# Performance work log

Measured on AMD Instinct MI355X. Metric: run time of the kernel, lower is better.

## Reference

```python
"""One inference step of a hybrid decoder trunk (1 layer) for a prompt group and a sample group
sharing the same weights.

Layer (pre-RMSNorm, plain residual adds):
  xn = RMSNorm(h)
  z  = xn @ w_in  (single combined projection; columns partitioned among head groups)
      [ q (8x128) | k (8x128) | v (8x128) | g (1024) | u (1024) | vg (1024) ]
  retention head group (8 heads): rotary q/k, multi-scale decay gamma_h = 1 - 2^(-5-h),
      chunkwise-recurrent form (chunk 128), per-head RMS group norm, swish(g) gate -> 1024 ch
  chunk spatial-gating head group (8 groups x 128 ch): u*(W_s[g] vn + b[g]) inside 128-aligned chunks,
      W_s masked lower-triangular (diagonal included), vn = LayerNorm(gelu(vg)) -> 1024 ch
  h = h + concat(ret, gmlp) @ w_o
  ConvFFN: a = RMSNorm(h) @ w_up (2*D_FF), causal depthwise conv width 3 over positions,
      split -> silu(gate) * up -> @ w_down ; h = h + ffn
  per-layer embedding: h = h + (p[i] @ w_ple_proj) * sigmoid(RMSNorm(h) @ w_ple_gate)
Final RMSNorm.

Inputs:
  x_prompt (BATCH, SEQ, D_MODEL), x_sample (DEC_BATCH, DEC_SEQ, D_MODEL)
  p_prompt (DEPTH, BATCH, SEQ, 256), p_sample (DEPTH, DEC_BATCH, DEC_SEQ, 256)
  state_ret  (DEPTH, DEC_BATCH, RET_HEADS, RET_DK, RET_DV)  retention recurrent matrix state
  state_conv (DEPTH, DEC_BATCH, CONV_W-1, 2*D_FF)          last 2 up-projected rows of the ConvFFN
  weights with leading DEPTH axis, g_final (D_MODEL,)
Outputs (tuple):
  y_prompt          (BATCH, SEQ, D_MODEL)
  y_sample          (DEC_BATCH, DEC_SEQ, D_MODEL)
  ret_state_prompt  (DEPTH, BATCH, RET_HEADS, RET_DK, RET_DV)
  conv_state_prompt (DEPTH, BATCH, CONV_W-1, 2*D_FF)
  ret_state_sample  (DEPTH, DEC_BATCH, RET_HEADS, RET_DK, RET_DV)
  conv_state_sample (DEPTH, DEC_BATCH, CONV_W-1, 2*D_FF)
  gm_v_sample       (DEPTH, DEC_BATCH, DEC_SEQ, GM_WIDTH)  normalised v rows of the new chunk
"""
import math
import jax, jax.numpy as jnp
from jax import lax

D_MODEL = 2048
BATCH = 4
SEQ = 2048
DEPTH = 1
DEC_BATCH = 128
DEC_SEQ = 1
PAST_LEN = 16384

RET_HEADS = 8
RET_DK = 128
RET_DV = 128
RET_QK = RET_HEADS * RET_DK
RET_WIDTH = RET_HEADS * RET_DV
RET_CHUNK = 128
GM_GROUPS = 8
GM_GROUP_DIM = 128
GM_WIDTH = GM_GROUPS * GM_GROUP_DIM
GM_CHUNK = 128
MIX_WIDTH = RET_WIDTH + GM_WIDTH
IN_COLS = 2 * RET_QK + 2 * RET_WIDTH + 2 * GM_WIDTH
D_FF = 5632
CONV_W = 3
PLE_DIM = 256
ROPE_THETA = 10000.0
EPS = 1e-6


_SPLITS = [RET_QK, 2 * RET_QK, 2 * RET_QK + RET_WIDTH, 2 * RET_QK + 2 * RET_WIDTH,
           2 * RET_QK + 2 * RET_WIDTH + GM_WIDTH]


def _rmsnorm(x, g):
    x32 = x.astype(jnp.float32)
    y = x32 * lax.rsqrt(jnp.mean(x32 * x32, axis=-1, keepdims=True) + EPS)
    return (y * g.astype(jnp.float32)).astype(x.dtype)


def _layernorm(x, g, b):
    x32 = x.astype(jnp.float32)
    mu = jnp.mean(x32, axis=-1, keepdims=True)
    xc = x32 - mu
    y = xc * lax.rsqrt(jnp.mean(xc * xc, axis=-1, keepdims=True) + EPS)
    return (y * g.astype(jnp.float32) + b.astype(jnp.float32)).astype(x.dtype)


def _rope(x, pos):
    dh = x.shape[-1]
    half = dh // 2
    inv = ROPE_THETA ** (-jnp.arange(0, dh, 2, dtype=jnp.float32) / dh)
    ang = pos.astype(jnp.float32)[:, None] * inv[None, :]
    cos = jnp.cos(ang)[None, :, None, :]
    sin = jnp.sin(ang)[None, :, None, :]
    x1, x2 = x[..., :half], x[..., half:]
    return jnp.concatenate([x1 * cos - x2 * sin, x2 * cos + x1 * sin], axis=-1)


def _ret_chunk_len(L):
    if L % RET_CHUNK == 0:
        return RET_CHUNK
    if L < RET_CHUNK:
        return L
    return math.gcd(L, RET_CHUNK)


def _retention(q, k, v, S0):
    """Chunkwise-recurrent retention, exactly equal to S_t = gamma S_{t-1} + k_t v_t^T, o_t = q_t S_t.
    q, k: (B, L, H, DK) f32; v: (B, L, H, DV) f32; S0: (B, H, DK, DV) f32."""
    B, L, H, _ = q.shape
    c = _ret_chunk_len(L)
    n = L // c
    log_g = jnp.log1p(-jnp.exp2(-5.0 - jnp.arange(H, dtype=jnp.float32)))
    idx = jnp.arange(c, dtype=jnp.float32)
    diff = idx[:, None] - idx[None, :]
    dmask = jnp.where(diff >= 0, jnp.exp(log_g[:, None, None] * jnp.maximum(diff, 0.0)), 0.0)
    q_dec = jnp.exp(log_g[:, None] * (idx + 1.0))[..., None]
    k_dec = jnp.exp(log_g[:, None] * (c - 1.0 - idx))[..., None]
    c_dec = jnp.exp(log_g * c)[:, None, None]

    def to_chunks(t):
        return t.reshape(B, n, c, H, t.shape[-1]).transpose(1, 0, 3, 2, 4)

    def step(S, xs):
        qc, kc, vc = xs
        sc = jnp.einsum('bhid,bhjd->bhij', qc, kc) * dmask
        o = (jnp.einsum('bhij,bhje->bhie', sc, vc)
             + jnp.einsum('bhid,bhde->bhie', qc * q_dec, S))
        S = S * c_dec + jnp.einsum('bhjd,bhje->bhde', kc * k_dec, vc)
        return S, o

    S, o = lax.scan(step, S0, (to_chunks(q), to_chunks(k), to_chunks(v)))
    o = o.transpose(1, 0, 3, 2, 4).reshape(B, L, H, -1)
    return o, S


def _chunk_spatial(vn, ws, bs):
    """Per-group causal position mixing inside 128-aligned chunks.
    vn: (B, L, GM_WIDTH); ws: (G, C, C); bs: (G, C). Position within chunk = t mod C."""
    B, L, C = vn.shape
    c = L if L <= GM_CHUNK else GM_CHUNK
    Lp = -(-L // c) * c
    if Lp != L:
        vn = jnp.pad(vn, ((0, 0), (0, Lp - L), (0, 0)))
    n = Lp // c
    vr = vn.reshape(B, n, c, GM_GROUPS, GM_GROUP_DIM)
    mask = jnp.tril(jnp.ones((c, c), dtype=bool))
    wm = jnp.where(mask[None], ws[:, :c, :c], 0.0).astype(vn.dtype)
    out = jnp.einsum('gts,bnsgd->bntgd', wm, vr) + bs[:, :c].T.astype(vn.dtype)[None, None, :, :, None]
    return out.reshape(B, Lp, C)[:, :L]


def _layer(h, p, pos, S0, conv_buf, g_attn, w_in, gm_ln_g, gm_ln_b, gm_ws, gm_bs, w_o,
           g_ffn, w_up, conv_w, conv_b, w_down, g_ple, w_ple_gate, w_ple_proj):
    B, L, _ = h.shape
    dt = h.dtype
    xn = _rmsnorm(h, g_attn)
    z = xn @ w_in
    q, k, v, g, u, vg = jnp.split(z, _SPLITS, axis=-1)
    q = _rope(q.reshape(B, L, RET_HEADS, RET_DK).astype(jnp.float32), pos)
    k = _rope(k.reshape(B, L, RET_HEADS, RET_DK).astype(jnp.float32), pos) * (RET_DK ** -0.5)
    v = v.reshape(B, L, RET_HEADS, RET_DV).astype(jnp.float32)
    o, S_new = _retention(q, k, v, S0.astype(jnp.float32))
    o = o * lax.rsqrt(jnp.mean(o * o, axis=-1, keepdims=True) + EPS)
    ret_out = o.reshape(B, L, RET_WIDTH).astype(dt) * jax.nn.silu(g)
    u = jax.nn.gelu(u)
    vn = _layernorm(jax.nn.gelu(vg), gm_ln_g, gm_ln_b)
    gm_out = u * _chunk_spatial(vn, gm_ws, gm_bs)
    h = h + jnp.concatenate([ret_out, gm_out], axis=-1) @ w_o
    a = _rmsnorm(h, g_ffn) @ w_up
    a_ext = jnp.concatenate([conv_buf.astype(dt), a], axis=1)
    ac = (a_ext[:, 0:L] * conv_w[0] + a_ext[:, 1:L + 1] * conv_w[1]
          + a_ext[:, 2:L + 2] * conv_w[2] + conv_b)
    gate, up = jnp.split(ac, 2, axis=-1)
    h = h + (jax.nn.silu(gate) * up) @ w_down
    conv_new = a_ext[:, -(CONV_W - 1):]
    h = h + (p.astype(dt) @ w_ple_proj) * jax.nn.sigmoid(_rmsnorm(h, g_ple) @ w_ple_gate)
    return h, S_new, conv_new, vn


def setup_inputs(seed: int = 0) -> dict:
    key = jax.random.key(seed)
    ks = jax.random.split(key, 24)
    f32 = jnp.float32
    nrm = lambda k, shp, s: jax.random.normal(k, shp, f32) * s
    return {
        "x_prompt": nrm(ks[0], (BATCH, SEQ, D_MODEL), 1.0),
        "x_sample": nrm(ks[1], (DEC_BATCH, DEC_SEQ, D_MODEL), 1.0),
        "p_prompt": nrm(ks[2], (DEPTH, BATCH, SEQ, PLE_DIM), 1.0),
        "p_sample": nrm(ks[3], (DEPTH, DEC_BATCH, DEC_SEQ, PLE_DIM), 1.0),
        "state_ret": nrm(ks[4], (DEPTH, DEC_BATCH, RET_HEADS, RET_DK, RET_DV), 0.3),
        "state_conv": nrm(ks[5], (DEPTH, DEC_BATCH, CONV_W - 1, 2 * D_FF), 1.0),
        "g_attn": 1.0 + nrm(ks[6], (DEPTH, D_MODEL), 0.02),
        "w_in": nrm(ks[7], (DEPTH, D_MODEL, IN_COLS), D_MODEL ** -0.5),
        "gm_ln_g": 1.0 + nrm(ks[8], (DEPTH, GM_WIDTH), 0.02),
        "gm_ln_b": nrm(ks[9], (DEPTH, GM_WIDTH), 0.02),
        "gm_ws": nrm(ks[10], (DEPTH, GM_GROUPS, GM_CHUNK, GM_CHUNK), GM_CHUNK ** -0.5),
        "gm_bs": 1.0 + nrm(ks[11], (DEPTH, GM_GROUPS, GM_CHUNK), 0.02),
        "w_o": nrm(ks[12], (DEPTH, MIX_WIDTH, D_MODEL), MIX_WIDTH ** -0.5),
        "g_ffn": 1.0 + nrm(ks[13], (DEPTH, D_MODEL), 0.02),
        "w_up": nrm(ks[14], (DEPTH, D_MODEL, 2 * D_FF), D_MODEL ** -0.5),
        "conv_w": nrm(ks[15], (DEPTH, CONV_W, 2 * D_FF), CONV_W ** -0.5),
        "conv_b": nrm(ks[16], (DEPTH, 2 * D_FF), 0.02),
        "w_down": nrm(ks[17], (DEPTH, D_FF, D_MODEL), D_FF ** -0.5),
        "g_ple": 1.0 + nrm(ks[18], (DEPTH, D_MODEL), 0.02),
        "w_ple_gate": nrm(ks[19], (DEPTH, D_MODEL, D_MODEL), D_MODEL ** -0.5),
        "w_ple_proj": nrm(ks[20], (DEPTH, PLE_DIM, D_MODEL), PLE_DIM ** -0.5),
        "g_final": 1.0 + nrm(ks[21], (D_MODEL,), 0.02),
    }


def reference(x_prompt, x_sample, p_prompt, p_sample, state_ret, state_conv,
              g_attn, w_in, gm_ln_g, gm_ln_b, gm_ws, gm_bs, w_o, g_ffn, w_up, conv_w, conv_b,
              w_down, g_ple, w_ple_gate, w_ple_proj, g_final):
    Bp, Lp, _ = x_prompt.shape
    Bs, Ls, _ = x_sample.shape
    pos_p = jnp.arange(Lp, dtype=jnp.int32)
    pos_s = PAST_LEN + jnp.arange(Ls, dtype=jnp.int32)
    hp, hs = x_prompt, x_sample
    ret_p, conv_p, ret_s, conv_s, gmv_s = [], [], [], [], []
    for i in range(DEPTH):
        w = (g_attn[i], w_in[i], gm_ln_g[i], gm_ln_b[i], gm_ws[i], gm_bs[i], w_o[i],
             g_ffn[i], w_up[i], conv_w[i], conv_b[i], w_down[i], g_ple[i], w_ple_gate[i], w_ple_proj[i])
        S0p = jnp.zeros((Bp, RET_HEADS, RET_DK, RET_DV), jnp.float32)
        cb0p = jnp.zeros((Bp, CONV_W - 1, 2 * D_FF), x_prompt.dtype)
        hp, Sp, cp, _ = _layer(hp, p_prompt[i], pos_p, S0p, cb0p, *w)
        hs, Ss, cs, vs = _layer(hs, p_sample[i], pos_s, state_ret[i], state_conv[i], *w)
        ret_p.append(Sp.astype(state_ret.dtype))
        conv_p.append(cp.astype(state_conv.dtype))
        ret_s.append(Ss.astype(state_ret.dtype))
        conv_s.append(cs.astype(state_conv.dtype))
        gmv_s.append(vs)
    y_prompt = _rmsnorm(hp, g_final)
    y_sample = _rmsnorm(hs, g_final)
    return (y_prompt, y_sample, jnp.stack(ret_p), jnp.stack(conv_p),
            jnp.stack(ret_s), jnp.stack(conv_s), jnp.stack(gmv_s))
```

## Files before the change

kernel.hip:

```cpp
#include <hip/hip_runtime.h>
#include <hip/hip_cooperative_groups.h>
#include <cstdio>
#include <cstdint>
#include <cmath>
namespace cg = cooperative_groups;

#ifndef MK_N_LAUNCHES
#define MK_N_LAUNCHES 1
#endif

namespace pg8 {
#define PG8_LAS __attribute__((address_space(3)))
typedef unsigned short bf16_t;
typedef short bf16x8 __attribute__((ext_vector_type(8)));
typedef float f32x4 __attribute__((ext_vector_type(4)));
typedef unsigned u32x4 __attribute__((ext_vector_type(4)));
constexpr int BM = 256, BK = 64, HALF = 128, HTB = HALF * BK * 2  , STAGE_BYTES = 8 * HTB, NXCD = 8, WGM = 8;

__host__ __device__ __forceinline__ int lds_byte(int r, int c) { const int st = (r >> 4) * 2 + (c >> 5), rr = r & 15, cc = c & 31, ob = rr * 64 + cc * 2; return st * 1024 + (ob ^ (((ob >> 9) & 1) << 5)); }
__host__ __device__ __forceinline__ void stage_rc(int b, int& R, int& C) { const int st = b / 1024, sb = b % 1024, swz = sb ^ (((sb >> 9) & 1) << 5); R = (st >> 1) * 16 + swz / 64; C = (st & 1) * 32 + (swz % 64) / 2; }
__host__ __device__ __forceinline__ int perm32(int rho) { const int n = rho >> 4, i = rho & 15; return 8 * (i >> 2) + 4 * n + (i & 3); }

struct Unit { int pm, pn; };
struct Gemm { const bf16_t* A; const bf16_t* Bt; int M, N, K; int ld = 0; };
// ... 170 lines not shown
__device__ __forceinline__ void xcd_barrier_complete(unsigned* bar, unsigned x, unsigned& nloc, unsigned& nx) {
    const unsigned G = gridDim.x * gridDim.y * gridDim.z;
    unsigned sum, cnt, mine, sp = 0u;
    for (;;) {
        sum = 0u; cnt = 0u; mine = 0u;
#pragma unroll
        for (unsigned j = 0; j < 16; ++j) { const unsigned c = xb_ld(&bar[XB_XCNT(j)]); sum += c; cnt += (c > 0u) ? 1u : 0u; mine = (j == x) ? c : mine; }
        if (sum == G) break;
        __builtin_amdgcn_s_sleep(1);
        if ((++sp & 255u) == 0u) { if (xb_ld(&bar[XB_TMO])) break; if (sp > XB_SPIN_CAP) { atomicAdd(&bar[XB_TMO], 1u); break; } }
    }
    nloc = mine > 0u ? mine : 1u; nx = cnt > 0u ? cnt : 1u;
}

__device__ __forceinline__ void xcd_barrier(const XcdBarrier& b) {
    asm volatile("s_waitcnt vmcnt(0)" ::: "memory");
    __syncthreads();
    if (threadIdx.x == 0) {
        unsigned* bar = b.bar;
        __builtin_amdgcn_s_waitcnt(0);
        unsigned nloc = b.st[0], nx = b.st[1];
        if (nloc == 0u) { xcd_barrier_complete(bar, b.x, nloc, nx); b.st[0] = nloc; b.st[1] = nx; }
        const unsigned old = xb_add(&bar[XB_XSUB(b.x)], 1u);
        const unsigned gen = old / nloc;
        if (old + 1u == (gen + 1u) * nloc) {
            __builtin_amdgcn_fence(__ATOMIC_RELEASE, "agent");
            asm volatile("s_waitcnt vmcnt(0)" ::: "memory");
            const unsigned og = xb_add(&bar[XB_TOP], 1u);
            const unsigned tg = og / nx;
            if (og + 1u == (tg + 1u) * nx) xb_add(&bar[XB_TOPGEN], 1u);
            else XB_SPIN(xb_ld(&bar[XB_TOPGEN]) == tg, bar);
            __builtin_amdgcn_fence(__ATOMIC_ACQUIRE, "agent");
            xb_add(&bar[XB_XGEN(b.x)], 1u);
            asm volatile("s_waitcnt vmcnt(0)" ::: "memory");
        } else {
            XB_SPIN(xb_ld(&bar[XB_XGEN(b.x)]) == gen, bar);
            __builtin_amdgcn_fence(__ATOMIC_ACQUIRE, "agent");
            asm volatile("s_waitcnt vmcnt(0)" ::: "memory");
        }
    }
    __syncthreads();
}

constexpr int MP = 8192, MS = 128, MT = MP + MS, D = 2048, NIN = 6144, NUP = 11264, DFF = 5632, PLE = 256, SEQ = 2048, NH = 8;
constexpr float EPS = 1e-6f;
constexpr int NPHASE = 10;
constexpr size_t MiB = 1u << 20;
constexpr size_t WS_BAR = 0, BAR_BYTES = 16384;
constexpr size_t WS_SS1 = 64 * 1024, WS_SS2 = 128 * 1024, WS_SS3 = 192 * 1024, WS_STATS = 256 * 1024;
constexpr size_t WS_RINV = 384 * 1024;
constexpr size_t WS_ROPE = 1 * MiB, WS_ROPES = 2 * MiB;
constexpr size_t WS_WIN = 4 * MiB, WS_WO = 28 * MiB, WS_WUP = 36 * MiB, WS_WDN = 80 * MiB, WS_WG = 102 * MiB, WS_WP = 110 * MiB;
constexpr size_t WS_AB = 112 * MiB, WS_PB = 145 * MiB, WS_MIX = 150 * MiB, WS_Z = 183 * MiB, WS_ACT = 183 * MiB, WS_KV = 281 * MiB, WS_PP = 281 * MiB;
constexpr size_t WS_RAW = 314 * MiB, WS_AS = 336 * MiB, WS_END = 346 * MiB;
static_assert(WS_AB + (size_t)MT * D * 2 <= WS_PB && WS_PB + (size_t)MT * PLE * 2 <= WS_MIX && WS_MIX + (size_t)MT * D * 2 <= WS_Z, "ws map 1");
static_assert(WS_Z + (size_t)MT * NIN * 2 <= WS_KV && WS_ACT + (size_t)MT * DFF * 2 <= WS_KV && WS_KV + (size_t)512 * 16384 * 4 <= WS_RAW, "ws map 2");
static_assert(WS_RAW + (size_t)128 * 4 * NUP * 4 <= WS_AS && WS_AS + (size_t)MS * NUP * 4 <= WS_END && WS_PP + (size_t)MT * D * 2 <= WS_RAW, "ws map 3");
constexpr size_t O_RETP = 17039360, O_CONVP = 17563648, O_RETS = 17653760, O_CONVS = 34430976, O_GMV = 37314560, O_END = 37445632;
constexpr int LDS_BYTES = 147456, MISC_OFF = LDS_BYTES - 256;
constexpr int LDP = 136;
constexpr int TILE_B = 128 * LDP * 2;

struct Params { const float* in[22]; float* out; unsigned char* ws; float log2g[8]; float invf[64]; int ph_lo, ph_hi, use_cg, pad; };

#define LDS_WAIT() asm volatile("s_waitcnt lgkmcnt(0)" ::: "memory")
__device__ __forceinline__ float lo16(unsigned u) { return __uint_as_float(u << 16); }
__device__ __forceinline__ float hi16(unsigned u) { return __uint_as_float(u & 0xffff0000u); }
__device__ __forceinline__ float bf2f(bf16 b) { return __uint_as_float((unsigned)b << 16); }
__device__ __forceinline__ unsigned pk2(float lo, float hi) { return pg8::cvt_pk_bf16(lo, hi); }
__device__ __forceinline__ bf16 f2bf(float f) { return (bf16)(pg8::cvt_pk_bf16(f, 0.f) & 0xffffu); }
__device__ __forceinline__ float sigmoid_(float x) { return __builtin_amdgcn_rcpf(1.0f + __builtin_amdgcn_exp2f(-1.44269504089f * x)); }
__device__ __forceinline__ float silu_(float x) { return x * sigmoid_(x); }
__device__ __forceinline__ float gelu_(float x) { return x * sigmoid_(1.5957691216f * (x + 0.044715f * x * x * x)); }
__device__ __forceinline__ float wave_sum(float v) {
#pragma unroll
    for (int o = 1; o < 64; o <<= 1) v += __shfl_xor(v, o);
    return v;
}
__device__ __forceinline__ void atomic_addf(float* p, float v) { (void)__hip_atomic_fetch_add(p, v, __ATOMIC_RELAXED, __HIP_MEMORY_SCOPE_AGENT); }
template <int CTRL> __device__ __forceinline__ float dppf(float x) { return __int_as_float(__builtin_amdgcn_mov_dpp(__float_as_int(x), CTRL, 0xf, 0xf, false)); }

using pg8::Unit;
struct EpiZ {
    static constexpr bool PERM = true, AFTER_DRAIN = false;
    bf16* Z;
    __device__ __forceinline__ void operator()(const f32x4 (&acc)[2][2][4][2], const Unit& u, int wr, int wc, int fr, int fq) const {
        const int row0 = u.pm * 256 + wr * 64 + fr, col0 = u.pn * 256 + wc * 32 + 8 * fq;
        const int mode = u.pn < 12 ? 0 : (u.pn < 16 ? 1 : 2);
#pragma unroll
        for (int ai = 0; ai < 2; ++ai)
#pragma unroll
            for (int m = 0; m < 4; ++m) { bf16* rowp = Z + (size_t)(row0 + ai * 128 + m * 16) * NIN + col0;
#pragma unroll
                for (int bj = 0; bj < 2; ++bj) { f32x4 v0 = acc[ai][bj][m][0], v1 = acc[ai][bj][m][1];
                    if (mode == 1) {
#pragma unroll
                        for (int j = 0; j < 4; ++j) { v0[j] = silu_(v0[j]); v1[j] = silu_(v1[j]); } }
                    else if (mode == 2) {
#pragma unroll
                        for (int j = 0; j < 4; ++j) { v0[j] = gelu_(v0[j]); v1[j] = gelu_(v1[j]); } }
                    v4u w; w.x = pk2(v0[0], v0[1]); w.y = pk2(v0[2], v0[3]); w.z = pk2(v1[0], v1[1]); w.w = pk2(v1[2], v1[3]);
                    *(v4u*)(rowp + bj * 128) = w; } }
    }
};
template <int BASE_BF16> struct EpiRes {
    const float* rowscale;
    static constexpr bool PERM = true, AFTER_DRAIN = false;
// ... 127 lines not shown
#pragma unroll
                      for (int j = 0; j < 4; ++j) { r1[j] = dppf<0x121>(up[j]); r2[j] = dppf<0x122>(up[j]); }
#pragma unroll
                      for (int j = 0; j < 4; ++j) { x1[j] = fr == 0 ? l1u[n][j] : r1[j]; x2[j] = fr < 2 ? l2u[n][j] : r2[j]; }
                      l1u[n] = r1; l2u[n] = r2;
                      const f32x4 w0 = wv[32 + n], w1 = wv[40 + n], w2 = wv[48 + n], bb = wv[56 + n];
                      o = (w0 * x2 + w1 * x1 + w2 * up + bb) * sg; }
                    wo[2 * n] = pk2(o[0], o[1]); wo[2 * n + 1] = pk2(o[2], o[3]); }
                *(v4u*)(act + (size_t)row * DFF + cg0) = wo; } }
    }
};

struct EpiAS {
    static constexpr bool PERM = false, AFTER_DRAIN = false;
    float* as; const float* ss1;
    __device__ __forceinline__ void operator()(const f32x4 (&acc)[2][2][4][2], const Unit& u, int wr, int wc, int fr, int fq) const {
#pragma unroll
        for (int m = 0; m < 4; ++m) { const int s_ = wr * 64 + m * 16 + fr; const float r = __builtin_amdgcn_rsqf(ss1[MP + s_] * (1.0f / D) + EPS);
#pragma unroll
            for (int n = 0; n < 2; ++n) { const int cg_ = u.pn * 128 + wc * 32 + 16 * n + 4 * fq;
                *(f32x4*)(as + (size_t)s_ * NUP + cg_) = acc[0][0][m][n] * r; *(f32x4*)(as + (size_t)s_ * NUP + DFF + cg_) = acc[0][1][m][n] * r; } }
    }
};
struct SampleOrder {
    int idx;
    __device__ __forceinline__ bool next(int i, Unit& u) const { if (i != 0 || idx < 0) return false; u.pm = MP / 256; u.pn = idx; return true; }
    __device__ __forceinline__ void a_ready(const Unit&) const {}
    __device__ __forceinline__ void done(const Unit&) const {}
};

struct ProjOrder {
    int first, nw;
    __device__ __forceinline__ bool next(int i, Unit& u) const { if (first < 0) return false; const int j = first + i * nw; if (j >= (MP / 256 + 1) * (D / 256)) return false; u.pm = j >> 3; u.pn = j & 7; return true; }
    __device__ __forceinline__ void a_ready(const Unit&) const {}
    __device__ __forceinline__ void done(const Unit&) const {}
};
struct EpiResS {
    static constexpr bool PERM = true, AFTER_DRAIN = false;
    const float* xs; bf16* hb; float* ss;
    __device__ __forceinline__ void operator()(const f32x4 (&acc)[2][2][4][2], const Unit& u, int wr, int wc, int fr, int fq) const {
        const int col0 = u.pn * 256 + wc * 32 + 8 * fq;
#pragma unroll
        for (int m = 0; m < 4; ++m) { const int s_ = wr * 64 + m * 16 + fr; float s = 0.f;
#pragma unroll
            for (int bj = 0; bj < 2; ++bj) { const size_t o_ = (size_t)s_ * D + col0 + bj * 128;
                const f32x4 o0 = *(const f32x4*)(xs + o_) + acc[0][bj][m][0], o1 = *(const f32x4*)(xs + o_ + 4) + acc[0][bj][m][1];
                v4u w; w.x = pk2(o0[0], o0[1]); w.y = pk2(o0[2], o0[3]); w.z = pk2(o1[0], o1[1]); w.w = pk2(o1[2], o1[3]); *(v4u*)(hb + o_) = w;
                s += ((o0[0] * o0[0] + o0[1] * o0[1]) + (o0[2] * o0[2] + o0[3] * o0[3])) + ((o1[0] * o1[0] + o1[1] * o1[1]) + (o1[2] * o1[2] + o1[3] * o1[3])); }
            s += __shfl_xor(s, 16); s += __shfl_xor(s, 32);
            if (fq == 0) atomic_addf(ss + s_, s); }
    }
};
template <int RT, int NK>
__device__ __forceinline__ void skinny_batch(f32x4 (&acc)[RT][2], const bf16* ap, const bf16* bp, int K) {
    bf16x8 bq[NK][2], aq[NK][RT];
#pragma unroll
    for (int kk = 0; kk < NK; ++kk) { bq[kk][0] = *(const bf16x8*)(bp + 32 * kk); bq[kk][1] = *(const bf16x8*)(bp + (size_t)16 * K + 32 * kk);
#pragma unroll
        for (int rt = 0; rt < RT; ++rt) aq[kk][rt] = *(const bf16x8*)(ap + (size_t)rt * 16 * K + 32 * kk); }
#pragma unroll
    for (int kk = 0; kk < NK; ++kk)
#pragma unroll
        for (int rt = 0; rt < RT; ++rt) { acc[rt][0] = __builtin_amdgcn_mfma_f32_16x16x32_bf16(bq[kk][0], aq[kk][rt], acc[rt][0], 0, 0, 0); acc[rt][1] = __builtin_amdgcn_mfma_f32_16x16x32_bf16(bq[kk][1], aq[kk][rt], acc[rt][1], 0, 0, 0); }
}
template <int RT, class F>
__device__ __forceinline__ void skinny_gemm(LAS unsigned char* lds, const bf16* A, const bf16* Bt, int N, int K, int u0, int ustride, const F& f) {
    const int tid = threadIdx.x, lane = tid & 63, w = tid >> 6, fr = lane & 15, fq = lane >> 4;
    constexpr int nrb = 8 / RT, ROWS = 16 * RT;
    const int nunits = nrb * (N / 32), kw = K / 8;
    LAS float* red = (LAS float*)lds;
    for (int u = u0; u < nunits; u += ustride) {
        const int rb = u % nrb, cb = u / nrb, row0 = rb * ROWS, col0 = cb * 32;
        f32x4 acc[RT][2];
#pragma unroll
        for (int rt = 0; rt < RT; ++rt) { acc[rt][0] = (f32x4){0.f, 0.f, 0.f, 0.f}; acc[rt][1] = (f32x4){0.f, 0.f, 0.f, 0.f}; }
        const bf16* ap = A + (size_t)(row0 + fr) * K + w * kw + 8 * fq;
        const bf16* bp = Bt + (size_t)(col0 + fr) * K + w * kw + 8 * fq;
        if constexpr (RT <= 2) {
            int k = 0;
            if (kw == 704) { skinny_batch<RT, 11>(acc, ap, bp, K); skinny_batch<RT, 11>(acc, ap + 352, bp + 352, K); k = 704; }
            for (; k + 256 <= kw; k += 256) skinny_batch<RT, 8>(acc, ap + k, bp + k, K);
            for (; k < kw; k += 32) skinny_batch<RT, 1>(acc, ap + k, bp + k, K);
        } else {
#pragma unroll 2
        for (int k = 0; k < kw; k += 32) {
            const bf16x8 b0 = *(const bf16x8*)(bp + k), b1 = *(const bf16x8*)(bp + (size_t)16 * K + k);
#pragma unroll
            for (int rt = 0; rt < RT; ++rt) { const bf16x8 av = *(const bf16x8*)(ap + (size_t)rt * 16 * K + k);
                acc[rt][0] = __builtin_amdgcn_mfma_f32_16x16x32_bf16(b0, av, acc[rt][0], 0, 0, 0);
                acc[rt][1] = __builtin_amdgcn_mfma_f32_16x16x32_bf16(b1, av, acc[rt][1], 0, 0, 0); }
        }
        }
#pragma unroll
        for (int rt = 0; rt < RT; ++rt)
#pragma unroll
            for (int ct = 0; ct < 2; ++ct) *(LAS f32x4*)(red + (w * ROWS + 16 * rt + fr) * 32 + 16 * ct + 4 * fq) = acc[rt][ct];
        __syncthreads();
#pragma unroll
        for (int it = 0; it < RT; ++it) { const int e = tid + 512 * it, r = e >> 5, c = e & 31; float v = 0.f;
#pragma unroll
            for (int ww = 0; ww < 8; ++ww) v += red[(ww * ROWS + r) * 32 + c];
            f(row0 + r, col0 + c, v); }
        __syncthreads();
    }
}
__device__ __forceinline__ float half_wave_sum(float v) {
#pragma unroll
    for (int o = 1; o < 32; o <<= 1) v += __shfl_xor(v, o);
    return v;
}

__device__ __forceinline__ void transpose_item(const float* W, int K, int N, const float* g, bf16* WT, bool upmap, LAS float* scr, int item, int lane) {
    const int nblk = N / 64, kb = item / nblk, nb = item % nblk, k0 = 64 * kb, n0 = 64 * nb;
    const float* src = W + (size_t)k0 * N + n0 + lane;
#pragma unroll
    for (int h = 0; h < 2; ++h) {
        float v[32];
#pragma unroll
        for (int i = 0; i < 32; ++i) v[i] = __builtin_nontemporal_load(src + (size_t)(32 * h + i) * N);
#pragma unroll
        for (int i = 0; i < 32; ++i) { float x = v[i]; if (g) x *= g[k0 + 32 * h + i]; scr[(32 * h + i) * 65 + lane] = x; }
    }
    LDS_WAIT(); asm volatile("" ::: "memory");
    const int c = lane & 7;
#pragma unroll
    for (int j = 0; j < 8; ++j) { const int n = (lane >> 3) + 8 * j; const LAS float* s = scr + (8 * c) * 65 + n;
        v4u o; o.x = pk2(s[0 * 65], s[1 * 65]); o.y = pk2(s[2 * 65], s[3 * 65]); o.z = pk2(s[4 * 65], s[5 * 65]); o.w = pk2(s[6 * 65], s[7 * 65]);
        int R = n0 + n; if (upmap) { const int half = R >= DFF ? 1 : 0, jj = R - half * DFF; R = 256 * (jj >> 7) + 128 * half + (jj & 127); }
        *(v4u*)(WT + (size_t)R * K + k0 + 8 * c) = o; }
    LDS_WAIT(); asm volatile("" ::: "memory");
}
__device__ __forceinline__ void rms_row_to_bf16(const float* xrow, bf16* orow, float* rinv, int lane) {
    const f32x4* xr = (const f32x4*)xrow + lane;
    f32x4 v[8]; float s = 0.f;
#pragma unroll
    for (int j = 0; j < 8; ++j) { v[j] = __builtin_nontemporal_load(xr + 64 * j);
 s += (v[j][0] * v[j][0] + v[j][1] * v[j][1]) + (v[j][2] * v[j][2] + v[j][3] * v[j][3]); }
    const float ms = wave_sum(s) * (1.0f / D) + EPS, r = __builtin_amdgcn_rsqf(ms);
    if (lane == 0) *rinv = __builtin_sqrtf(ms);
    v2u* o8 = (v2u*)orow + lane;
#pragma unroll
// ... 122 lines not shown
    unsigned char* ws = a.ws;
#define x_p (a.in[0])
#define x_s (a.in[1])
#define p_p (a.in[2])
#define p_s (a.in[3])
#define state_ret (a.in[4])
#define state_conv (a.in[5])
#define gm_ln_g (a.in[8])
#define gm_ln_b (a.in[9])
#define gm_ws (a.in[10])
#define gm_bs (a.in[11])
#define conv_w (a.in[15])
#define conv_b (a.in[16])
#define g_final (a.in[21])
#define out (a.out)
#define SS1 ((float*)(ws + WS_SS1))
#define SS2 ((float*)(ws + WS_SS2))
#define SS3 ((float*)(ws + WS_SS3))
#define STATS ((float*)(ws + WS_STATS))
#define ROPE ((float*)(ws + WS_ROPE))
#define ROPES ((float*)(ws + WS_ROPES))
#define Win_t ((bf16*)(ws + WS_WIN))
#define Wo_t ((bf16*)(ws + WS_WO))
#define Wup_t ((bf16*)(ws + WS_WUP))
#define Wdn_t ((bf16*)(ws + WS_WDN))
#define Wg_t ((bf16*)(ws + WS_WG))
#define Wp_t ((bf16*)(ws + WS_WP))
#define AB ((bf16*)(ws + WS_AB))
#define PB ((bf16*)(ws + WS_PB))
#define MIX ((bf16*)(ws + WS_MIX))
#define Z ((bf16*)(ws + WS_Z))
#define ACT ((bf16*)(ws + WS_ACT))
#define KV ((float*)(ws + WS_KV))
#define PP ((bf16*)(ws + WS_PP))
#define RAW ((float*)(ws + WS_RAW))
#define AS ((float*)(ws + WS_AS))

    volatile LAS unsigned* MISC = (volatile LAS unsigned*)(lds + MISC_OFF);
    if (tid < 64) MISC[tid] = 0u;
    __syncthreads();
    XcdBarrier bar; bar.bar = (unsigned*)(ws + WS_BAR); bar.x = 0; bar.st = nullptr;
    if (MK_N_LAUNCHES == 1) bar = xcd_barrier_post((unsigned*)(ws + WS_BAR), MISC + 8);
    const int lo = a.ph_lo, hi = a.ph_hi;
#ifndef PHMASK
#define PHMASK 0xffff
#endif
#define IN(k) (((PHMASK >> (k)) & 1) && lo <= (k) && (k) < hi)
#define SEAM(k) do { if (IN(k) && IN((k) + 1)) { if (a.use_cg) cg::this_grid().sync(); else xcd_barrier(bar); } } while (0)

    if (IN(0)) {
        LAS float* scr = (LAS float*)(lds + wave * 16640);
        constexpr int I_IN = (D / 64) * (NIN / 64);
        for (int it = gw; it < I_IN; it += NGW) transpose_item(a.in[7], D, NIN, a.in[6], Win_t, false, scr, it, lane);
        for (int m = gw; m < MT; m += NGW) rms_row_to_bf16(m < MP ? x_p + (size_t)m * D : x_s + (size_t)(m - MP) * D, AB + (size_t)m * D, (float*)(ws + WS_RINV) + m, lane);
        for (int i = gt; i < MT * PLE / 4; i += NGT) { const f32x4 v = __builtin_nontemporal_load(i < MP * PLE / 4 ? (const f32x4*)p_p + i : (const f32x4*)p_s + (i - MP * PLE / 4)); v2u w; w.x = pk2(v[0], v[1]); w.y = pk2(v[2], v[3]); ((v2u*)PB)[i] = w; }
        for (int i = gt; i < SEQ * 64 + 64; i += NGT) { const int pos = i < SEQ * 64 ? (i >> 6) : 16384, fi = i & 63;
            const float ang = (float)pos * a.invf[fi]; double t = (double)ang * 0.15915494309189535; t -= __builtin_rint(t); const float rev = (float)t;
            float* dst = i < SEQ * 64 ? ROPE + 2 * (size_t)i : ROPES + 2 * fi; dst[0] = __builtin_amdgcn_cosf(rev); dst[1] = __builtin_amdgcn_sinf(rev); }
        for (int i = gt; i < MT; i += NGT) { SS1[i] = 0.f; SS2[i] = 0.f; SS3[i] = 0.f; }
    }
    SEAM(0);

    if (IN(1)) {
        { pg8::Gemm g{AB, Win_t, MP, NIN, D}; pg8::StaticOrder S; S.init(MP, NIN, G, blk); EpiZ E{Z};
          pg8::gemm_phase<EpiZ, pg8::StaticOrder, true, true>(lds, g, S, E); }
        auto f = [&](int s, int n, float v) { const float o = n < 3072 ? v : (n < 4096 ? silu_(v) : gelu_(v)); Z[(size_t)(MP + s) * NIN + n] = f2bf(o); };
        skinny_gemm<8>(lds, AB + (size_t)MP * D, Win_t, NIN, D, blk, G, f);
    }
    SEAM(1);

    if (IN(2)) {
        for (int pass = 0; pass < 2; ++pass) {
        if ((pass ^ (blk & 1)) == 0) {
        { LAS float* qs = (LAS float*)lds; LAS float* ks = qs + 128; LAS float* vs = ks + 128; LAS float* red = vs + 128;
          const int e4 = tid & 31, dg = tid >> 5;
          for (int u = blk; u < MS * NH; u += G) { const int s = u >> 3, h = u & 7; const bf16* zr = Z + (size_t)(MP + s) * NIN;
            const float* S0 = state_ret + (size_t)u * 16384 + 4 * e4; float* S1 = out + O_RETS + (size_t)u * 16384 + 4 * e4;
            f32x4 s0[8];
#pragma unroll
            for (int i = 0; i < 8; ++i) s0[i] = __builtin_nontemporal_load((const f32x4*)(S0 + (dg + 16 * i) * 128));
            if (tid < 64) { const float c = ROPES[2 * tid], sn = ROPES[2 * tid + 1];
                const float q1 = bf2f(zr[128 * h + tid]), q2 = bf2f(zr[128 * h + 64 + tid]), k1 = bf2f(zr[1024 + 128 * h + tid]), k2 = bf2f(zr[1024 + 128 * h + 64 + tid]);
                qs[tid] = q1 * c - q2 * sn; qs[tid + 64] = q2 * c + q1 * sn; ks[tid] = (k1 * c - k2 * sn) * 0.08838834764831845f; ks[tid + 64] = (k2 * c + k1 * sn) * 0.08838834764831845f; }
            else if (tid < 192) vs[tid - 64] = bf2f(zr[2048 + 128 * h + tid - 64]);
            unsigned gg = 0u; if (tid < 64) gg = *(const unsigned*)(zr + 3072 + 128 * h + 2 * tid);
            __syncthreads();
            const float gamma = 1.0f - __builtin_amdgcn_exp2f((float)(-5 - h));
            const f32x4 vv = *(const LAS f32x4*)(vs + 4 * e4); f32x4 o = {0.f, 0.f, 0.f, 0.f};
#pragma unroll
            for (int i = 0; i < 8; ++i) { const int d = dg + 16 * i; const f32x4 sn = s0[i] * gamma + vv * ks[d]; __builtin_nontemporal_store(sn, (f32x4*)(S1 + d * 128)); o += sn * qs[d]; }
            *(LAS f32x4*)(red + dg * 128 + 4 * e4) = o;
            __syncthreads();
            if (tid < 64) { float o0 = 0.f, o1 = 0.f;
#pragma unroll
                for (int i = 0; i < 16; ++i) { o0 += red[i * 128 + 2 * tid]; o1 += red[i * 128 + 2 * tid + 1]; }
                const float r = __builtin_amdgcn_rsqf(wave_sum(o0 * o0 + o1 * o1) * (1.0f / 128.0f) + EPS);
                *(unsigned*)(MIX + (size_t)(MP + s) * D + 128 * h + 2 * tid) = pk2(o0 * r * lo16(gg), o1 * r * hi16(gg)); }
            __syncthreads(); } }
        } else {
        { LAS bf16* Kt = (LAS bf16*)lds; LAS bf16* Vt = (LAS bf16*)(lds + TILE_B);
          for (int u = blk; u < 512; u += G) { const int b = u >> 7, h = (u >> 4) & 7, c = u & 15; const size_t R0 = (size_t)b * SEQ + 128 * c;
            RopeX kx; RopeCS cs; TileX vx;
            rope_load(kx, Z + R0 * NIN + 1024 + 128 * h, tid); rope_cs_load(cs, ROPE + (size_t)(128 * c) * 128, tid); tile_load(vx, Z + R0 * NIN + 2048 + 128 * h, tid);
            rope_commit<false, true>(Kt, kx, cs, 0.08838834764831845f, a.log2g[h], tid);
            tile_commit_N(Vt, vx, tid);
            __syncthreads();
            f32x4 acc[8];
#pragma unroll
            for (int ct = 0; ct < 8; ++ct) acc[ct] = (f32x4){0.f, 0.f, 0.f, 0.f};
            mm128_tt(acc, Kt, Vt, wave, lane);
            float* kv = KV + (size_t)u * 16384 + (16 * wave + fr) * 128 + 4 * fq;
#pragma unroll
            for (int ct = 0; ct < 8; ++ct) *(f32x4*)(kv + 16 * ct) = acc[ct];
            __syncthreads(); } }
        for (int r0 = gw; r0 < MP; r0 += 2 * NGW) { const int r1 = r0 + NGW;
            const bf16* p0 = Z + (size_t)r0 * NIN + 5120 + 16 * lane; const bf16* p1 = Z + (size_t)(r1 < MP ? r1 : r0) * NIN + 5120 + 16 * lane;
            const v4u xa0 = *(const v4u*)p0, xa1 = *(const v4u*)(p0 + 8), xb0 = *(const v4u*)p1, xb1 = *(const v4u*)(p1 + 8);
            float va[16], vb[16];
#pragma unroll
            for (int j = 0; j < 4; ++j) { va[2 * j] = lo16(xa0[j]); va[2 * j + 1] = hi16(xa0[j]); va[8 + 2 * j] = lo16(xa1[j]); va[8 + 2 * j + 1] = hi16(xa1[j]);
// ... 144 lines not shown
                w.x = pk2((acc[ct][0] + bsv) * lo16(uu[ct].x), (acc[ct][1] + bsv) * hi16(uu[ct].x)); w.y = pk2((acc[ct][2] + bsv) * lo16(uu[ct].y), (acc[ct][3] + bsv) * hi16(uu[ct].y)); *(v2u*)(mp + 16 * ct) = w; }
            __syncthreads(); }
        }
        if (blk & 1) convert_rest();
    }
    SEAM(3);

    if (IN(4)) {
        { pg8::Gemm g{MIX, Wo_t, MP, D, D}; pg8::StaticOrder S; S.init(MP, D, G, blk); EpiRes<2> E{(const float*)(ws + WS_RINV), nullptr, AB, SS1};
          pg8::gemm_phase<EpiRes<2>, pg8::StaticOrder, true, true>(lds, g, S, E); }
    }
    SEAM(4);

    if (IN(5)) {
        unsigned* p3s_cnt = (unsigned*)(ws + WS_BAR) + 3584;
        if (blk >= 248) {
            { pg8::Gemm g{MIX, Wo_t, MP + 256, D, D}; SampleOrder S{blk - 248}; EpiResS E{x_s, AB + (size_t)MP * D, SS1 + MP};
              pg8::gemm_phase<EpiResS, SampleOrder, true, true>(lds, g, S, E); }
            asm volatile("s_waitcnt vmcnt(0)" ::: "memory"); __syncthreads();
            if (tid == 0) { __builtin_amdgcn_fence(__ATOMIC_RELEASE, "agent"); asm volatile("s_waitcnt vmcnt(0)" ::: "memory"); (void)__hip_atomic_fetch_add(p3s_cnt, 1u, __ATOMIC_RELAXED, __HIP_MEMORY_SCOPE_AGENT); }
        }
        { pg8::Gemm g{AB, Wup_t, MP, NUP, D}; pg8::StaticOrder S; S.init(MP, NUP, G, blk); EpiUp E{ACT, RAW, SS1, conv_w, conv_b, (LAS float*)(lds + 131072)};
          pg8::gemm_phase<EpiUp, pg8::StaticOrder, true, true>(lds, g, S, E); }
        if (blk >= 128 && blk - 128 < NUP / 256) {
            if (tid == 0) { unsigned spins = 0; while (__hip_atomic_load(p3s_cnt, __ATOMIC_RELAXED, __HIP_MEMORY_SCOPE_AGENT) < 8u) { __builtin_amdgcn_s_sleep(4); if (++spins > (1u << 22)) break; } }
            __syncthreads();
            __builtin_amdgcn_fence(__ATOMIC_ACQUIRE, "agent"); asm volatile("s_waitcnt vmcnt(0)" ::: "memory"); }
        { pg8::Gemm g{AB, Wup_t, MP + 256, NUP, D}; SampleOrder S{(blk >= 128 && blk - 128 < NUP / 256) ? blk - 128 : -1}; EpiAS E{AS, SS1};
          pg8::gemm_phase<EpiAS, SampleOrder, true, true>(lds, g, S, E); }
        { int Kp = PLE; asm volatile("" : "+s"(Kp));
          constexpr int nbusy = (MP / 256 * (NUP / 256) + NUP / 256) - 5 * 256;
          pg8::Gemm g{PB, Wp_t, MP + 256, D, Kp}; ProjOrder S{(blk >= nbusy && blk < 248) ? blk - nbusy : -1, 248 - nbusy}; EpiPP E{PP};
          pg8::gemm_phase<EpiPP, ProjOrder, true, true>(lds, g, S, E); }
    }
    SEAM(5);

    if (IN(6)) {
        for (int i = gt; i < 128 * 2 * (DFF / 4); i += NGT) { const int c4 = i % (DFF / 4), gr = i / (DFF / 4), rr = gr & 1, Gp = gr >> 1, c = 4 * c4; const bool first = (Gp & 31) == 0;
            const float* rg = RAW + (size_t)Gp * 4 * NUP; const float* rp = rg - 4 * NUP; const f32x4 z4 = {0.f, 0.f, 0.f, 0.f};
            f32x4 a0g, a0u, a1g, a1u, a2g, a2u;
            a0g = *(const f32x4*)(rg + (2 + rr) * NUP + c); a0u = *(const f32x4*)(rg + (2 + rr) * NUP + DFF + c);
            if (rr) { a1g = *(const f32x4*)(rg + 2 * NUP + c); a1u = *(const f32x4*)(rg + 2 * NUP + DFF + c); a2g = first ? z4 : *(const f32x4*)(rp + NUP + c); a2u = first ? z4 : *(const f32x4*)(rp + NUP + DFF + c); }
            else { a1g = first ? z4 : *(const f32x4*)(rp + NUP + c); a1u = first ? z4 : *(const f32x4*)(rp + NUP + DFF + c); a2g = first ? z4 : *(const f32x4*)(rp + c); a2u = first ? z4 : *(const f32x4*)(rp + DFF + c); }
            const f32x4 ag = *(const f32x4*)(conv_w + c) * a2g + *(const f32x4*)(conv_w + NUP + c) * a1g + *(const f32x4*)(conv_w + 2 * NUP + c) * a0g + *(const f32x4*)(conv_b + c);
            const f32x4 au = *(const f32x4*)(conv_w + DFF + c) * a2u + *(const f32x4*)(conv_w + NUP + DFF + c) * a1u + *(const f32x4*)(conv_w + 2 * NUP + DFF + c) * a0u + *(const f32x4*)(conv_b + DFF + c);
            v2u w; w.x = pk2(silu_(ag[0]) * au[0], silu_(ag[1]) * au[1]); w.y = pk2(silu_(ag[2]) * au[2], silu_(ag[3]) * au[3]);
            *(v2u*)(ACT + (size_t)(64 * Gp + rr) * DFF + c) = w; }
        for (int i = gt; i < MS * (DFF / 4); i += NGT) { const int c4 = i % (DFF / 4), s = i / (DFF / 4), c = 4 * c4;
            const float* sc0 = state_conv + (size_t)s * 2 * NUP; const float* sc1 = sc0 + NUP; const float* as = AS + (size_t)s * NUP;
            const f32x4 a0g = *(const f32x4*)(as + c), a0u = *(const f32x4*)(as + DFF + c), a1g = *(const f32x4*)(sc1 + c), a1u = *(const f32x4*)(sc1 + DFF + c), a2g = *(const f32x4*)(sc0 + c), a2u = *(const f32x4*)(sc0 + DFF + c);
            const f32x4 ag = *(const f32x4*)(conv_w + c) * a2g + *(const f32x4*)(conv_w + NUP + c) * a1g + *(const f32x4*)(conv_w + 2 * NUP + c) * a0g + *(const f32x4*)(conv_b + c);
            const f32x4 au = *(const f32x4*)(conv_w + DFF + c) * a2u + *(const f32x4*)(conv_w + NUP + DFF + c) * a1u + *(const f32x4*)(conv_w + 2 * NUP + DFF + c) * a0u + *(const f32x4*)(conv_b + DFF + c);
            v2u w; w.x = pk2(silu_(ag[0]) * au[0], silu_(ag[1]) * au[1]); w.y = pk2(silu_(ag[2]) * au[2], silu_(ag[3]) * au[3]);
            *(v2u*)(ACT + (size_t)(MP + s) * DFF + c) = w;
            float* cs = out + O_CONVS + (size_t)s * 2 * NUP; *(f32x4*)(cs + c) = a1g; *(f32x4*)(cs + DFF + c) = a1u; *(f32x4*)(cs + NUP + c) = a0g; *(f32x4*)(cs + NUP + DFF + c) = a0u; }
        for (int i = gt; i < 4 * 2 * (NUP / 4); i += NGT) { const int c4 = i % (NUP / 4), bk = i / (NUP / 4), b = bk >> 1, k = bk & 1;
            *(f32x4*)(out + O_CONVP + (size_t)bk * NUP + 4 * c4) = *(const f32x4*)(RAW + ((size_t)(32 * b + 31) * 4 + k) * NUP + 4 * c4); }
    }
    SEAM(6);

    if (IN(7)) {
        { pg8::Gemm g{ACT, Wdn_t, MP, D, DFF}; pg8::StaticOrder S; S.init(MP, D, G, blk); EpiRes<1> E{nullptr, nullptr, AB, SS2};
          pg8::gemm_phase<EpiRes<1>, pg8::StaticOrder, true, true>(lds, g, S, E); }
        auto f = [&](int s, int n, float v) { const size_t o_ = (size_t)(MP + s) * D + n; const float o = bf2f(AB[o_]) + v; AB[o_] = f2bf(o);
            const float q = half_wave_sum(o * o); if ((lane & 31) == 0) atomic_addf(SS2 + MP + s, q); };
        skinny_gemm<2>(lds, ACT + (size_t)MP * DFF, Wdn_t, D, DFF, blk, G, f);
    }
    SEAM(7);

    if (IN(8)) {
#ifndef T_B
        { pg8::Gemm g{AB, Wg_t, MP, D, D}; pg8::StaticOrder S; S.init(MP, D, G, blk); EpiGate E{PP, AB, out, SS2, SS3};
          pg8::gemm_phase<EpiGate, pg8::StaticOrder, true, true>(lds, g, S, E); }
#endif
#ifndef T_D
        auto f2 = [&](int s, int n, float v) { const size_t o_ = (size_t)(MP + s) * D + n; const float r2 = __builtin_amdgcn_rsqf(SS2[MP + s] * (1.0f / D) + EPS);
            const float o = bf2f(AB[o_]) + bf2f(PP[o_]) * sigmoid_(r2 * v); out[o_] = o; const float q = half_wave_sum(o * o); if ((lane & 31) == 0) atomic_addf(SS3 + MP + s, q); };
        skinny_gemm<2>(lds, AB + (size_t)MP * D, Wg_t, D, D, blk, G, f2);
#endif
    }
    SEAM(8);

    if (IN(9)) {
        { const f32x4* gr = (const f32x4*)g_final + lane; f32x4 gv[8];
#pragma unroll
          for (int j = 0; j < 8; ++j) gv[j] = gr[64 * j];
          for (int m0 = gw; m0 < MT; m0 += 2 * NGW) { const int m1 = m0 + NGW; const bool two = m1 < MT;
            f32x4* h0 = (f32x4*)(out + (size_t)m0 * D) + lane; f32x4* h1 = (f32x4*)(out + (size_t)(two ? m1 : m0) * D) + lane;
            f32x4 a0[8], a1[8];
#pragma unroll
            for (int j = 0; j < 8; ++j) { a0[j] = h0[64 * j]; a1[j] = h1[64 * j]; }
            const float r0 = __builtin_amdgcn_rsqf(SS3[m0] * (1.0f / D) + EPS), r1 = __builtin_amdgcn_rsqf(SS3[two ? m1 : m0] * (1.0f / D) + EPS);
#pragma unroll
            for (int j = 0; j < 8; ++j) __builtin_nontemporal_store(a0[j] * gv[j] * r0, h0 + 64 * j);
            if (two) {
#pragma unroll
                for (int j = 0; j < 8; ++j) __builtin_nontemporal_store(a1[j] * gv[j] * r1, h1 + 64 * j); } } }
    }
#undef IN
#undef SEAM
}
#undef x_p
#undef x_s
#undef p_p
#undef p_s
#undef state_ret
#undef state_conv
#undef gm_ln_g
#undef gm_ln_b
#undef gm_ws
#undef gm_bs
#undef conv_w
#undef conv_b
#undef g_final
#undef out
#undef SS1
#undef SS2
#undef SS3
#undef STATS
#undef ROPE
#undef ROPES
#undef Win_t
#undef Wo_t
#undef Wup_t
#undef Wdn_t
#undef Wg_t
#undef Wp_t
#undef AB
#undef PB
#undef MIX
#undef Z
// ... 41 lines not shown
```

Before: 1.066 ms.

## Store skinny-GEMM sample activations in k-chunk-major tiled layout

The 128 sample-row activations fed to the skinny GEMMs (input projection, down projection, gate projection) are now written into a tiled layout where each 32-wide k chunk holds all 128 rows contiguously. The skinny GEMM A-operand loads switch to that layout, so a wave's loads for one k step fall in a contiguous 8 KiB block instead of being strided by K across rows. The producers (sample RMSNorm, conv/silu, residual epilogue) write into new workspace regions, and the residual AB row for samples is no longer updated in place. The intent is better coalescing and cache locality for the A reads, at the cost of scattered writes and layout coupling that assumes exactly 128 rows.

```diff
diff --git a/kernel.hip b/kernel.hip
--- a/kernel.hip
+++ b/kernel.hip
@@ -246,7 +246,7 @@
 constexpr size_t WS_ROPE = 1 * MiB, WS_ROPES = 2 * MiB;
 constexpr size_t WS_WIN = 4 * MiB, WS_WO = 28 * MiB, WS_WUP = 36 * MiB, WS_WDN = 80 * MiB, WS_WG = 102 * MiB, WS_WP = 110 * MiB;
 constexpr size_t WS_AB = 112 * MiB, WS_PB = 145 * MiB, WS_MIX = 150 * MiB, WS_Z = 183 * MiB, WS_ACT = 183 * MiB, WS_KV = 281 * MiB, WS_PP = 281 * MiB;
-constexpr size_t WS_RAW = 314 * MiB, WS_AS = 336 * MiB, WS_END = 346 * MiB;
+constexpr size_t WS_RAW = 314 * MiB, WS_AS = 336 * MiB, WS_AF1 = 342 * MiB, WS_AF6 = 343 * MiB, WS_AF7 = 345 * MiB, WS_END = 346 * MiB;
 static_assert(WS_AB + (size_t)MT * D * 2 <= WS_PB && WS_PB + (size_t)MT * PLE * 2 <= WS_MIX && WS_MIX + (size_t)MT * D * 2 <= WS_Z, "ws map 1");
 static_assert(WS_Z + (size_t)MT * NIN * 2 <= WS_KV && WS_ACT + (size_t)MT * DFF * 2 <= WS_KV && WS_KV + (size_t)512 * 16384 * 4 <= WS_RAW, "ws map 2");
 static_assert(WS_RAW + (size_t)128 * 4 * NUP * 4 <= WS_AS && WS_AS + (size_t)MS * NUP * 4 <= WS_END && WS_PP + (size_t)MT * D * 2 <= WS_RAW, "ws map 3");
@@ -480,12 +480,12 @@
     }
 };
 template <int RT, int NK>
-__device__ __forceinline__ void skinny_batch(f32x4 (&acc)[RT][2], const bf16* ap, const bf16* bp, int K) {
+__device__ __forceinline__ void skinny_batch(f32x4 (&acc)[RT][2], const bf16* ap, const bf16* bp, int K, int as_rt, int as_k) {
     bf16x8 bq[NK][2], aq[NK][RT];
 #pragma unroll
     for (int kk = 0; kk < NK; ++kk) { bq[kk][0] = *(const bf16x8*)(bp + 32 * kk); bq[kk][1] = *(const bf16x8*)(bp + (size_t)16 * K + 32 * kk);
 #pragma unroll
-        for (int rt = 0; rt < RT; ++rt) aq[kk][rt] = *(const bf16x8*)(ap + (size_t)rt * 16 * K + 32 * kk); }
+        for (int rt = 0; rt < RT; ++rt) aq[kk][rt] = *(const bf16x8*)(ap + (size_t)rt * as_rt + (size_t)kk * as_k); }
 #pragma unroll
     for (int kk = 0; kk < NK; ++kk)
 #pragma unroll
@@ -502,19 +502,19 @@
         f32x4 acc[RT][2];
 #pragma unroll
         for (int rt = 0; rt < RT; ++rt) { acc[rt][0] = (f32x4){0.f, 0.f, 0.f, 0.f}; acc[rt][1] = (f32x4){0.f, 0.f, 0.f, 0.f}; }
-        const bf16* ap = A + (size_t)(row0 + fr) * K + w * kw + 8 * fq;
+        const bf16* ap = A + ((size_t)(w * (kw >> 5)) * 128 + row0 + fr) * 32 + 8 * fq; constexpr int as_rt = 512, as_k = 4096;
         const bf16* bp = Bt + (size_t)(col0 + fr) * K + w * kw + 8 * fq;
         if constexpr (RT <= 2) {
             int k = 0;
-            if (kw == 704) { skinny_batch<RT, 11>(acc, ap, bp, K); skinny_batch<RT, 11>(acc, ap + 352, bp + 352, K); k = 704; }
-            for (; k + 256 <= kw; k += 256) skinny_batch<RT, 8>(acc, ap + k, bp + k, K);
-            for (; k < kw; k += 32) skinny_batch<RT, 1>(acc, ap + k, bp + k, K);
+            if (kw == 704) { skinny_batch<RT, 11>(acc, ap, bp, K, as_rt, as_k); skinny_batch<RT, 11>(acc, ap + (size_t)11 * as_k, bp + 352, K, as_rt, as_k); k = 704; }
+            for (; k + 256 <= kw; k += 256) skinny_batch<RT, 8>(acc, ap + (size_t)(k >> 5) * as_k, bp + k, K, as_rt, as_k);
+            for (; k < kw; k += 32) skinny_batch<RT, 1>(acc, ap + (size_t)(k >> 5) * as_k, bp + k, K, as_rt, as_k);
         } else {
 #pragma unroll 2
         for (int k = 0; k < kw; k += 32) {
             const bf16x8 b0 = *(const bf16x8*)(bp + k), b1 = *(const bf16x8*)(bp + (size_t)16 * K + k);
 #pragma unroll
-            for (int rt = 0; rt < RT; ++rt) { const bf16x8 av = *(const bf16x8*)(ap + (size_t)rt * 16 * K + k);
+            for (int rt = 0; rt < RT; ++rt) { const bf16x8 av = *(const bf16x8*)(ap + (size_t)rt * as_rt + (size_t)(k >> 5) * as_k);
                 acc[rt][0] = __builtin_amdgcn_mfma_f32_16x16x32_bf16(b0, av, acc[rt][0], 0, 0, 0);
                 acc[rt][1] = __builtin_amdgcn_mfma_f32_16x16x32_bf16(b1, av, acc[rt][1], 0, 0, 0); }
         }
@@ -743,7 +743,14 @@
         LAS float* scr = (LAS float*)(lds + wave * 16640);
         constexpr int I_IN = (D / 64) * (NIN / 64);
         for (int it = gw; it < I_IN; it += NGW) transpose_item(a.in[7], D, NIN, a.in[6], Win_t, false, scr, it, lane);
-        for (int m = gw; m < MT; m += NGW) rms_row_to_bf16(m < MP ? x_p + (size_t)m * D : x_s + (size_t)(m - MP) * D, AB + (size_t)m * D, (float*)(ws + WS_RINV) + m, lane);
+        for (int m = gw; m < MP; m += NGW) rms_row_to_bf16(x_p + (size_t)m * D, AB + (size_t)m * D, (float*)(ws + WS_RINV) + m, lane);
+        for (int sr = gw; sr < MS; sr += NGW) {
+            const f32x4* xr = (const f32x4*)(x_s + (size_t)sr * D) + lane; f32x4 v[8]; float ssum = 0.f;
+#pragma unroll
+            for (int j = 0; j < 8; ++j) { v[j] = xr[64 * j]; ssum += (v[j][0] * v[j][0] + v[j][1] * v[j][1]) + (v[j][2] * v[j][2] + v[j][3] * v[j][3]); }
+            const float r = __builtin_amdgcn_rsqf(wave_sum(ssum) * (1.0f / D) + EPS); bf16* af = (bf16*)(ws + WS_AF1);
+#pragma unroll
+            for (int j = 0; j < 8; ++j) { const int k = 4 * lane + 256 * j; v2u w; w.x = pk2(v[j][0] * r, v[j][1] * r); w.y = pk2(v[j][2] * r, v[j][3] * r); *(v2u*)(af + ((size_t)(k >> 5) * 128 + sr) * 32 + (k & 31)) = w; } }
         for (int i = gt; i < MT * PLE / 4; i += NGT) { const f32x4 v = __builtin_nontemporal_load(i < MP * PLE / 4 ? (const f32x4*)p_p + i : (const f32x4*)p_s + (i - MP * PLE / 4)); v2u w; w.x = pk2(v[0], v[1]); w.y = pk2(v[2], v[3]); ((v2u*)PB)[i] = w; }
         for (int i = gt; i < SEQ * 64 + 64; i += NGT) { const int pos = i < SEQ * 64 ? (i >> 6) : 16384, fi = i & 63;
             const float ang = (float)pos * a.invf[fi]; double t = (double)ang * 0.15915494309189535; t -= __builtin_rint(t); const float rev = (float)t;
@@ -756,7 +763,7 @@
         { pg8::Gemm g{AB, Win_t, MP, NIN, D}; pg8::StaticOrder S; S.init(MP, NIN, G, blk); EpiZ E{Z};
           pg8::gemm_phase<EpiZ, pg8::StaticOrder, true, true>(lds, g, S, E); }
         auto f = [&](int s, int n, float v) { const float o = n < 3072 ? v : (n < 4096 ? silu_(v) : gelu_(v)); Z[(size_t)(MP + s) * NIN + n] = f2bf(o); };
-        skinny_gemm<8>(lds, AB + (size_t)MP * D, Win_t, NIN, D, blk, G, f);
+        skinny_gemm<8>(lds, (const bf16*)(ws + WS_AF1), Win_t, NIN, D, blk, G, f);
     }
     SEAM(1);
 
@@ -1007,7 +1014,7 @@
             const f32x4 ag = *(const f32x4*)(conv_w + c) * a2g + *(const f32x4*)(conv_w + NUP + c) * a1g + *(const f32x4*)(conv_w + 2 * NUP + c) * a0g + *(const f32x4*)(conv_b + c);
             const f32x4 au = *(const f32x4*)(conv_w + DFF + c) * a2u + *(const f32x4*)(conv_w + NUP + DFF + c) * a1u + *(const f32x4*)(conv_w + 2 * NUP + DFF + c) * a0u + *(const f32x4*)(conv_b + DFF + c);
             v2u w; w.x = pk2(silu_(ag[0]) * au[0], silu_(ag[1]) * au[1]); w.y = pk2(silu_(ag[2]) * au[2], silu_(ag[3]) * au[3]);
-            *(v2u*)(ACT + (size_t)(MP + s) * DFF + c) = w;
+            *(v2u*)((bf16*)(ws + WS_AF6) + ((size_t)(c >> 5) * 128 + s) * 32 + (c & 31)) = w;
             float* cs = out + O_CONVS + (size_t)s * 2 * NUP; *(f32x4*)(cs + c) = a1g; *(f32x4*)(cs + DFF + c) = a1u; *(f32x4*)(cs + NUP + c) = a0g; *(f32x4*)(cs + NUP + DFF + c) = a0u; }
         for (int i = gt; i < 4 * 2 * (NUP / 4); i += NGT) { const int c4 = i % (NUP / 4), bk = i / (NUP / 4), b = bk >> 1, k = bk & 1;
             *(f32x4*)(out + O_CONVP + (size_t)bk * NUP + 4 * c4) = *(const f32x4*)(RAW + ((size_t)(32 * b + 31) * 4 + k) * NUP + 4 * c4); }
@@ -1017,9 +1024,9 @@
     if (IN(7)) {
         { pg8::Gemm g{ACT, Wdn_t, MP, D, DFF}; pg8::StaticOrder S; S.init(MP, D, G, blk); EpiRes<1> E{nullptr, nullptr, AB, SS2};
           pg8::gemm_phase<EpiRes<1>, pg8::StaticOrder, true, true>(lds, g, S, E); }
-        auto f = [&](int s, int n, float v) { const size_t o_ = (size_t)(MP + s) * D + n; const float o = bf2f(AB[o_]) + v; AB[o_] = f2bf(o);
+        auto f = [&](int s, int n, float v) { const size_t o_ = (size_t)(MP + s) * D + n; const float o = bf2f(AB[o_]) + v; ((bf16*)(ws + WS_AF7))[((size_t)(n >> 5) * 128 + s) * 32 + (n & 31)] = f2bf(o);
             const float q = half_wave_sum(o * o); if ((lane & 31) == 0) atomic_addf(SS2 + MP + s, q); };
-        skinny_gemm<2>(lds, ACT + (size_t)MP * DFF, Wdn_t, D, DFF, blk, G, f);
+        skinny_gemm<2>(lds, (const bf16*)(ws + WS_AF6), Wdn_t, D, DFF, blk, G, f);
     }
     SEAM(7);
 
@@ -1030,8 +1037,8 @@
 #endif
 #ifndef T_D
         auto f2 = [&](int s, int n, float v) { const size_t o_ = (size_t)(MP + s) * D + n; const float r2 = __builtin_amdgcn_rsqf(SS2[MP + s] * (1.0f / D) + EPS);
-            const float o = bf2f(AB[o_]) + bf2f(PP[o_]) * sigmoid_(r2 * v); out[o_] = o; const float q = half_wave_sum(o * o); if ((lane & 31) == 0) atomic_addf(SS3 + MP + s, q); };
-        skinny_gemm<2>(lds, AB + (size_t)MP * D, Wg_t, D, D, blk, G, f2);
+            const float o = bf2f(((const bf16*)(ws + WS_AF7))[((size_t)(n >> 5) * 128 + s) * 32 + (n & 31)]) + bf2f(PP[o_]) * sigmoid_(r2 * v); out[o_] = o; const float q = half_wave_sum(o * o); if ((lane & 31) == 0) atomic_addf(SS3 + MP + s, q); };
+        skinny_gemm<2>(lds, (const bf16*)(ws + WS_AF7), Wg_t, D, D, blk, G, f2);
 #endif
     }
     SEAM(8);
```

Result: no change. 1.065 ms (-0.1%).
